# Kernel tuning notes

Measured on AMD Instinct MI355X. Metric: run time of the kernel, lower is better.

## Reference

```python
"""Hybrid autoregressive decoder layer (DEPTH layers, then a final RMSNorm).

Per layer (pre-RMSNorm on every sub-layer, plain residual adds):
  x += 0.5 * SwiGLU_1(rms(x))                        macaron first half-step FFN
  h  = rms(x); [q|k|v|u] = h @ w_in                  one combined input projection
       head group A (8 heads x 64): stick-breaking attention on q,k,v (strictly causal, no softmax, no positions)
       head group B (4 channel groups x 128): causal multi-scale pooling of u (windows 2,4,8,16) minus token,
                                              per-group linear map, per-channel scale
  x += concat(A, B) @ w_out                          one output projection
  x += CrossAttn(rms(x), rms(mem))                   4-head cross-attention into memory tokens
  x += 0.5 * SwiGLU_2(rms(x))                        macaron second half-step FFN
y = rms_final(x)

Inputs:  x   (BATCH, SEQ, D_MODEL) float32
         mem (BATCH, MEM_LEN, D_MODEL) float32
         per-layer parameters stacked on a leading DEPTH axis
Output:  (BATCH, SEQ, D_MODEL) float32
"""
import jax, jax.numpy as jnp
from jax import lax

D_MODEL = 1024
BATCH = 32
SEQ = 2048
DEPTH = 1

MEM_LEN = 256
D_MIX = D_MODEL
SB_HEAD_DIM = 64
SB_WIDTH = D_MIX // 2
SB_HEADS = SB_WIDTH // SB_HEAD_DIM
POOL_WIDTH = D_MIX - SB_WIDTH
POOL_WINDOWS = (2, 4, 8, 16)
POOL_GROUPS = len(POOL_WINDOWS)
POOL_GROUP_DIM = POOL_WIDTH // POOL_GROUPS
IN_COLS = 3 * SB_WIDTH + POOL_WIDTH
Q_BLOCK = 128
MEM_HEADS = 4
MEM_HEAD_DIM = D_MODEL // MEM_HEADS
D_FF = 256 * ((8 * D_MODEL // 3 + 255) // 256)
FFN_RESIDUAL_WEIGHT = 0.5
EPS = 1e-6


def rmsnorm(x, g):
    xf = x.astype(jnp.float32)
    xf = xf * lax.rsqrt(jnp.mean(xf * xf, axis=-1, keepdims=True) + EPS)
    return xf.astype(x.dtype) * g


def swiglu(h, w_gate, w_up, w_down):
    return (jax.nn.silu(h @ w_gate) * (h @ w_up)) @ w_down


def stick_breaking_attention(q, k, v):
    """q, k, v: (B, H, S, Dh). A[t,s] = beta[t,s] * prod_{s<j<t} (1 - beta[t,j]), s < t."""
    S = q.shape[2]
    scale = q.shape[-1] ** -0.5
    outs = []
    for i in range(S // Q_BLOCK):
        q0 = i * Q_BLOCK
        kv_len = q0 + Q_BLOCK
        q_blk = q[:, :, q0:kv_len]
        k_pre = k[:, :, :kv_len]
        v_pre = v[:, :, :kv_len]
        z = jnp.einsum("bhqd,bhkd->bhqk", q_blk, k_pre).astype(jnp.float32) * scale
        q_pos = q0 + jnp.arange(Q_BLOCK)
        k_pos = jnp.arange(kv_len)
        strict = k_pos[None, :] < q_pos[:, None]
        log_rest = jnp.where(strict, jax.nn.log_sigmoid(-z), 0.0)
        suffix = lax.cumsum(log_rest, axis=3, reverse=True) - log_rest
        a = jnp.where(strict, jnp.exp(jax.nn.log_sigmoid(z) + suffix), 0.0)
        outs.append(jnp.einsum("bhqk,bhkd->bhqd", a.astype(v.dtype), v_pre))
    return jnp.concatenate(outs, axis=2)


def causal_multiscale_pool(u):
    """u: (B, S, POOL_WIDTH) -> trailing-window mean per channel group minus the token, (B, S, G, Dg)."""
    B, S, _ = u.shape
    uf = u.astype(jnp.float32).reshape(B, S, POOL_GROUPS, POOL_GROUP_DIM)
    cs = jnp.concatenate([jnp.zeros_like(uf[:, :1]), jnp.cumsum(uf, axis=1)], axis=1)
    pos = jnp.arange(S)
    pooled = []
    for g, w in enumerate(POOL_WINDOWS):
        hi = cs[:, 1:, g]
        lo = cs[:, jnp.maximum(pos + 1 - w, 0), g]
        count = jnp.minimum(pos + 1, w).astype(jnp.float32)
        pooled.append((hi - lo) / count[None, :, None])
    pooled = jnp.stack(pooled, axis=2)
    return (pooled - uf).astype(u.dtype)


def memory_cross_attention(h, mem_n, w_q, w_kv, w_o):
    B, S, _ = h.shape
    M = mem_n.shape[1]
    q = (h @ w_q).reshape(B, S, MEM_HEADS, MEM_HEAD_DIM)
    kv = (mem_n @ w_kv).reshape(B, M, 2, MEM_HEADS, MEM_HEAD_DIM)
    k, v = kv[:, :, 0], kv[:, :, 1]
    s = jnp.einsum("bshd,bmhd->bhsm", q, k).astype(jnp.float32) * (MEM_HEAD_DIM ** -0.5)
    p = jax.nn.softmax(s, axis=-1).astype(v.dtype)
    o = jnp.einsum("bhsm,bmhd->bshd", p, v).reshape(B, S, D_MODEL)
    return o @ w_o


def parallel_head_group_mixer(h, w_in, w_pool, pool_scale, w_out):
    B, S, _ = h.shape
    proj = h @ w_in
    q, k, v, u = jnp.split(proj, [SB_WIDTH, 2 * SB_WIDTH, 3 * SB_WIDTH], axis=-1)
    to_heads = lambda t: t.reshape(B, S, SB_HEADS, SB_HEAD_DIM).transpose(0, 2, 1, 3)
    o_sb = stick_breaking_attention(to_heads(q), to_heads(k), to_heads(v))
    o_sb = o_sb.transpose(0, 2, 1, 3).reshape(B, S, SB_WIDTH)
    pooled = causal_multiscale_pool(u)
    o_pool = jnp.einsum("bsgc,gcd->bsgd", pooled, w_pool).reshape(B, S, POOL_WIDTH) * pool_scale
    return jnp.concatenate([o_sb, o_pool], axis=-1) @ w_out


def setup_inputs(seed: int = 0) -> dict:
    key = jax.random.key(seed)
    ks = jax.random.split(key, 24)

    def dense(k, shape, fan_in):
        return jax.random.normal(k, shape, jnp.float32) * fan_in ** -0.5

    def gain(k, shape):
        return 1.0 + 0.02 * jax.random.normal(k, shape, jnp.float32)

    L, D = DEPTH, D_MODEL
    return {
        "x": jax.random.normal(ks[0], (BATCH, SEQ, D), jnp.float32),
        "mem": jax.random.normal(ks[1], (BATCH, MEM_LEN, D), jnp.float32),
        "ffn1_norm": gain(ks[2], (L, D)),
        "ffn1_w_gate": dense(ks[3], (L, D, D_FF), D),
        "ffn1_w_up": dense(ks[4], (L, D, D_FF), D),
        "ffn1_w_down": dense(ks[5], (L, D_FF, D), D_FF),
        "mix_norm": gain(ks[6], (L, D)),
        "w_in": dense(ks[7], (L, D, IN_COLS), D),
        "w_pool": dense(ks[8], (L, POOL_GROUPS, POOL_GROUP_DIM, POOL_GROUP_DIM), POOL_GROUP_DIM),
        "pool_scale": gain(ks[9], (L, POOL_WIDTH)),
        "w_out": dense(ks[10], (L, D_MIX, D), D_MIX),
        "mem_q_norm": gain(ks[11], (L, D)),
        "mem_kv_norm": gain(ks[12], (L, D)),
        "mem_w_q": dense(ks[13], (L, D, D), D),
        "mem_w_kv": dense(ks[14], (L, D, 2 * D), D),
        "mem_w_o": dense(ks[15], (L, D, D), D),
        "ffn2_norm": gain(ks[16], (L, D)),
        "ffn2_w_gate": dense(ks[17], (L, D, D_FF), D),
        "ffn2_w_up": dense(ks[18], (L, D, D_FF), D),
        "ffn2_w_down": dense(ks[19], (L, D_FF, D), D_FF),
        "final_norm": gain(ks[20], (D,)),
    }


def reference(x, mem, ffn1_norm, ffn1_w_gate, ffn1_w_up, ffn1_w_down, mix_norm, w_in, w_pool,
              pool_scale, w_out, mem_q_norm, mem_kv_norm, mem_w_q, mem_w_kv, mem_w_o,
              ffn2_norm, ffn2_w_gate, ffn2_w_up, ffn2_w_down, final_norm):
    for l in range(DEPTH):
        x = x + FFN_RESIDUAL_WEIGHT * swiglu(rmsnorm(x, ffn1_norm[l]), ffn1_w_gate[l], ffn1_w_up[l], ffn1_w_down[l])
        x = x + parallel_head_group_mixer(rmsnorm(x, mix_norm[l]), w_in[l], w_pool[l], pool_scale[l], w_out[l])
        x = x + memory_cross_attention(rmsnorm(x, mem_q_norm[l]), rmsnorm(mem, mem_kv_norm[l]),
                                       mem_w_q[l], mem_w_kv[l], mem_w_o[l])
        x = x + FFN_RESIDUAL_WEIGHT * swiglu(rmsnorm(x, ffn2_norm[l]), ffn2_w_gate[l], ffn2_w_up[l], ffn2_w_down[l])
    return rmsnorm(x, final_norm)
```

## Files before the change

kernel.hip:

```cpp
#include <hip/hip_runtime.h>
#include <hip/hip_cooperative_groups.h>
#include <cstdio>
#include <cstdint>
namespace cg = cooperative_groups;

#ifndef MK_LAUNCHES_PER_PHASE
#define MK_LAUNCHES_PER_PHASE 0
#endif

constexpr int BATCH = 32, SEQ = 2048, DM = 1024, T = BATCH * SEQ, DFF = 2816, MEM = 256, TM = BATCH * MEM;
constexpr int INC = 2048;
constexpr float LOG2E = 1.4426950408889634f;
constexpr float C2_SB = 0.125f * LOG2E;
constexpr float C2_MEM = 0.0625f * LOG2E;
constexpr float EPS = 1e-6f;

#define LAS __attribute__((address_space(3)))
typedef unsigned short bf16_t;
typedef short bf16x8 __attribute__((ext_vector_type(8)));
typedef short s16x4 __attribute__((ext_vector_type(4)));
typedef float f32x4 __attribute__((ext_vector_type(4)));
typedef float f32x16 __attribute__((ext_vector_type(16)));
typedef unsigned u32x4 __attribute__((ext_vector_type(4)));
typedef unsigned u32x2 __attribute__((ext_vector_type(2)));

__device__ __forceinline__ unsigned cvt_pk_bf16(float lo, float hi) { unsigned r; asm volatile("v_cvt_pk_bf16_f32 %0, %1, %2" : "=v"(r) : "v"(lo), "v"(hi)); return r; }
__device__ __forceinline__ float bf_lo(unsigned w) { return __uint_as_float(w << 16); }
__device__ __forceinline__ float bf_hi(unsigned w) { return __uint_as_float(w & 0xffff0000u); }
__device__ __forceinline__ float wave_sum(float v) {
#pragma unroll
    for (int o = 1; o < 64; o <<= 1) v += __shfl_xor(v, o);
    return v;
}
__device__ __forceinline__ float dot4(f32x4 v) { return (v[0] * v[0] + v[1] * v[1]) + (v[2] * v[2] + v[3] * v[3]); }
__device__ __forceinline__ float rstd4(f32x4 a) { return __builtin_amdgcn_rsqf(((a[0] + a[1]) + (a[2] + a[3])) * (1.f / DM) + EPS); }

namespace pg8 {
constexpr int BM = 256, BK = 64, HALF = 128, HTB = HALF * BK * 2, STAGE_BYTES = 8 * HTB, NXCD = 8, WGM = 8;
__host__ __device__ __forceinline__ int lds_byte(int r, int c) { const int st = (r >> 4) * 2 + (c >> 5), rr = r & 15, cc = c & 31, ob = rr * 64 + cc * 2; return st * 1024 + (ob ^ (((ob >> 9) & 1) << 5)); }
__host__ __device__ __forceinline__ void stage_rc(int b, int& R, int& C) { const int st = b / 1024, sb = b % 1024, swz = sb ^ (((sb >> 9) & 1) << 5); R = (st >> 1) * 16 + swz / 64; C = (st & 1) * 32 + (swz % 64) / 2; }
__host__ __device__ __forceinline__ int perm32(int rho) { const int n = rho >> 4, i = rho & 15; return 8 * (i >> 2) + 4 * n + (i & 3); }

struct Unit { int pm, pn; };
struct Gemm { const bf16_t* A; const bf16_t* Bt; int lda, ldb, K; long a_pm, a_pn, b_pn, b_pb; int pn_shift; long b_ph;
    __device__ __forceinline__ const char* abase(const Unit& u) const { return (const char*)A + (size_t)u.pm * a_pm + (size_t)(u.pn >> pn_shift) * a_pn; }
    __device__ __forceinline__ const char* bbase(const Unit& u) const { return (const char*)Bt + (size_t)(u.pn & ((1 << pn_shift) - 1)) * b_pn + (size_t)(u.pn >> pn_shift) * b_ph + (size_t)(u.pm >> 3) * b_pb; } };

struct StaticOrder {
    int nM, nN, nwg, G, c, rev;
// ... 21 lines not shown
}
typedef float f32x2 __attribute__((ext_vector_type(2)));
struct EpiSwiGLU {
    bf16_t* O; const float* ssq;
    __device__ __forceinline__ void operator()(const f32x4 (&acc)[2][2][4][2], const Unit& u, int wr, int wc, int fr, int fq, LAS unsigned char* scr) const {
        const int row0 = u.pm * BM + wr * 64 + fr, col0 = u.pn * HALF + wc * 32 + 8 * fq;
        float rsv[2][4]; panel_rstd(ssq, scr, u.pm, wr, fr, rsv);
#pragma unroll
        for (int ai = 0; ai < 2; ++ai)
#pragma unroll
            for (int m = 0; m < 4; ++m) {
                const int row = row0 + ai * HALF + m * 16; const float rs = rsv[ai][m], rs2 = rs * rs, ce = -rs * LOG2E; unsigned w[4];
#pragma unroll
                for (int n = 0; n < 2; ++n)
#pragma unroll
                    for (int j = 0; j < 4; j += 2) {
                        const f32x2 g = {acc[ai][0][m][n][j], acc[ai][0][m][n][j + 1]}, up = {acc[ai][1][m][n][j], acc[ai][1][m][n][j + 1]};
                        const f32x2 t = g * ce; f32x2 d; d.x = __builtin_amdgcn_exp2f(t.x); d.y = __builtin_amdgcn_exp2f(t.y); d = d + 1.0f;
                        f32x2 r; r.x = __builtin_amdgcn_rcpf(d.x); r.y = __builtin_amdgcn_rcpf(d.y);
                        const f32x2 o = (g * up) * (r * rs2); w[n * 2 + (j >> 1)] = cvt_pk_bf16(o.x, o.y); }
                *(u32x4*)(O + (size_t)row * DFF + col0) = (u32x4){w[0], w[1], w[2], w[3]}; }
    }
};
struct EpiResid {
    bf16_t* R; float* ssq; float alpha;
    __device__ __forceinline__ void operator()(const f32x4 (&acc)[2][2][4][2], const Unit& u, int wr, int wc, int fr, int fq, LAS unsigned char* scr) const {
        const int row0 = u.pm * BM + wr * 64 + fr, col0 = u.pn * BM + wc * 32 + 8 * fq;
        LAS float* tab = (LAS float*)scr;
        u32x4 bv[2][4][2];
#pragma unroll
        for (int ai = 0; ai < 2; ++ai)
#pragma unroll
            for (int m = 0; m < 4; ++m)
#pragma unroll
                for (int bj = 0; bj < 2; ++bj) bv[ai][m][bj] = *(const u32x4*)(R + (size_t)(row0 + ai * HALF + m * 16) * DM + col0 + bj * HALF);
#pragma unroll
        for (int ai = 0; ai < 2; ++ai)
#pragma unroll
            for (int m = 0; m < 4; ++m) {
                const int row = row0 + ai * HALF + m * 16; float s = 0.f;
#pragma unroll
                for (int bj = 0; bj < 2; ++bj) { const u32x4 b = bv[ai][m][bj];
                    const f32x4 b0 = {bf_lo(b.x), bf_hi(b.x), bf_lo(b.y), bf_hi(b.y)}, b1 = {bf_lo(b.z), bf_hi(b.z), bf_lo(b.w), bf_hi(b.w)};
                    const f32x4 v0 = b0 + acc[ai][bj][m][0] * alpha, v1 = b1 + acc[ai][bj][m][1] * alpha;
                    u32x4 w; w.x = cvt_pk_bf16(v0[0], v0[1]); w.y = cvt_pk_bf16(v0[2], v0[3]); w.z = cvt_pk_bf16(v1[0], v1[1]); w.w = cvt_pk_bf16(v1[2], v1[3]);
                    *(u32x4*)(R + (size_t)row * DM + col0 + bj * HALF) = w;
                    s += dot4(v0) + dot4(v1); }
                s += __shfl_xor(s, 16); s += __shfl_xor(s, 32); if (fq == 0) tab[(ai * HALF + wr * 64 + m * 16 + fr) * 4 + wc] = s;
            }
        asm volatile("s_waitcnt lgkmcnt(0)" ::: "memory"); __builtin_amdgcn_s_barrier(); asm volatile("" ::: "memory");
        const int t = threadIdx.x;
        if (t < BM) { const f32x4 v = *(const LAS f32x4*)(tab + t * 4); ssq[(size_t)(u.pm * BM + t) * 4 + u.pn] = (v[0] + v[1]) + (v[2] + v[3]); }
    }
};
struct EpiScale {
    bf16_t* O; int ldc; const float* ssq; long pm_stride, pn_stride; int pn_shift; long ph_stride;
    __device__ __forceinline__ void operator()(const f32x4 (&acc)[2][2][4][2], const Unit& u, int wr, int wc, int fr, int fq, LAS unsigned char* scr) const {
        const int lr0 = wr * 64 + fr, lc0 = wc * 32 + 8 * fq;
        bf16_t* Ot = O + (size_t)u.pm * pm_stride + (size_t)(u.pn & ((1 << pn_shift) - 1)) * pn_stride + (size_t)(u.pn >> pn_shift) * ph_stride;
        float rsv[2][4];
        if (ssq) panel_rstd(ssq, scr, u.pm, wr, fr, rsv);
        else {
#pragma unroll
            for (int ai = 0; ai < 2; ++ai)
#pragma unroll
                for (int m = 0; m < 4; ++m) rsv[ai][m] = 1.0f; }
#pragma unroll
        for (int ai = 0; ai < 2; ++ai)
#pragma unroll
            for (int m = 0; m < 4; ++m) {
                const int lr = lr0 + ai * HALF + m * 16; const float rs = rsv[ai][m];
#pragma unroll
                for (int bj = 0; bj < 2; ++bj) { const f32x4 v0 = acc[ai][bj][m][0] * rs, v1 = acc[ai][bj][m][1] * rs;
                    u32x4 w; w.x = cvt_pk_bf16(v0[0], v0[1]); w.y = cvt_pk_bf16(v0[2], v0[3]); w.z = cvt_pk_bf16(v1[0], v1[1]); w.w = cvt_pk_bf16(v1[2], v1[3]);
                    *(u32x4*)(Ot + (size_t)lr * ldc + lc0 + bj * HALF) = w; } }
    }
};
struct EpiSoftmax {
    bf16_t* P; const float* ssq;
    __device__ __forceinline__ void operator()(f32x4 (&acc)[2][2][4][2], const Unit& u, int wr, int wc, int fr, int fq, LAS unsigned char* scr) const {
        LAS float* tab = (LAS float*)scr;
        LAS float* tab2 = (LAS float*)(scr + 6144);
        float rsv[2][4]; panel_rstd(ssq, scr, u.pm, wr, fr, rsv);
#pragma unroll
        for (int ai = 0; ai < 2; ++ai)
#pragma unroll
            for (int m = 0; m < 4; ++m) {
                float mx = -3.0e38f; const float rs = rsv[ai][m];
#pragma unroll
                for (int bj = 0; bj < 2; ++bj)
#pragma unroll
                    for (int n = 0; n < 2; ++n) { acc[ai][bj][m][n] = acc[ai][bj][m][n] * rs; const f32x4 x = acc[ai][bj][m][n]; mx = fmaxf(mx, fmaxf(fmaxf(x[0], x[1]), fmaxf(x[2], x[3]))); }
                mx = fmaxf(mx, __shfl_xor(mx, 16)); mx = fmaxf(mx, __shfl_xor(mx, 32));
                if (fq == 0) tab[(ai * HALF + wr * 64 + m * 16 + fr) * 4 + wc] = mx;
            }
        asm volatile("s_waitcnt lgkmcnt(0)" ::: "memory"); __builtin_amdgcn_s_barrier(); asm volatile("" ::: "memory");
#pragma unroll
        for (int ai = 0; ai < 2; ++ai)
#pragma unroll
            for (int m = 0; m < 4; ++m) {
                const int lr = ai * HALF + wr * 64 + m * 16 + fr;
                const f32x4 t = *(const LAS f32x4*)(tab + lr * 4); const float mx = fmaxf(fmaxf(t[0], t[1]), fmaxf(t[2], t[3])); float sm = 0.f;
#pragma unroll
                for (int bj = 0; bj < 2; ++bj)
#pragma unroll
                    for (int n = 0; n < 2; ++n) { f32x4 v;
#pragma unroll
                        for (int j = 0; j < 4; ++j) v[j] = __builtin_amdgcn_exp2f(acc[ai][bj][m][n][j] - mx);
                        acc[ai][bj][m][n] = v; sm += (v[0] + v[1]) + (v[2] + v[3]); }
                sm += __shfl_xor(sm, 16); sm += __shfl_xor(sm, 32); if (fq == 0) tab2[lr * 4 + wc] = sm;
            }
        asm volatile("s_waitcnt lgkmcnt(0)" ::: "memory"); __builtin_amdgcn_s_barrier(); asm volatile("" ::: "memory");
        const int row0 = u.pm * BM + wr * 64 + fr, col0 = u.pn * BM + wc * 32 + 8 * fq;
#pragma unroll
        for (int ai = 0; ai < 2; ++ai)
#pragma unroll
            for (int m = 0; m < 4; ++m) {
                const int lr = ai * HALF + wr * 64 + m * 16 + fr, row = row0 + ai * HALF + m * 16;
                const f32x4 t = *(const LAS f32x4*)(tab2 + lr * 4); const float inv = 1.0f / ((t[0] + t[1]) + (t[2] + t[3]));
#pragma unroll
                for (int bj = 0; bj < 2; ++bj) { const f32x4 v0 = acc[ai][bj][m][0] * inv, v1 = acc[ai][bj][m][1] * inv;
                    u32x4 w; w.x = cvt_pk_bf16(v0[0], v0[1]); w.y = cvt_pk_bf16(v0[2], v0[3]); w.z = cvt_pk_bf16(v1[0], v1[1]); w.w = cvt_pk_bf16(v1[2], v1[3]);
                    *(u32x4*)(P + (size_t)row * DM + col0 + bj * HALF) = w; } }
    }
};

template <class Epi, int ESTORES = 0>
__device__ __forceinline__ void gemm_phase(LAS unsigned char* lds, LAS unsigned char* scr, const Gemm g, const StaticOrder& S, const Epi& E) {
    const int tid = threadIdx.x, wid = __builtin_amdgcn_readfirstlane(tid >> 6), lane = tid & 63, wr = wid >> 2, wc = wid & 3, fr = lane & 15, fq = lane >> 4;
    const int K = g.K, nt = K / BK;
    unsigned voffA[2], voffB[2];
#pragma unroll
    for (int i = 0; i < 2; ++i) { int R, C; stage_rc(tid * 16 + i * 8192, R, C); const int Rb = (R & ~31) + perm32(R & 31);
        voffA[i] = (unsigned)(R * g.lda + C) * 2u; voffB[i] = (unsigned)(Rb * g.ldb + C) * 2u; }
    const size_t kstep = (size_t)(BK * 2);
    const size_t hstepA = (size_t)HALF * g.lda * 2, hstepB = (size_t)HALF * g.ldb * 2;
    const unsigned ldsw = (unsigned)wid * 1024u; const unsigned ldsbase = (unsigned)(size_t)lds;
    const int aoff = lds_byte(wr * 64 + fr, fq * 8), boff = lds_byte(wc * 32 + fr, fq * 8);
#define PG8_SA(b, h) (((b) * 2 + (h)) * HTB)
#define PG8_SB(b, h) ((4 + (b) * 2 + (h)) * HTB)
#define PG8_STAGE(bufoff, gbase, voff) do { _Pragma("unroll") for (int _i = 0; _i < 2; ++_i) { unsigned _keep; \
        asm volatile("s_mov_b32 %0, m0\n\ts_mov_b32 m0, %3\n\ts_nop 0\n\tglobal_load_lds_dwordx4 %1, %2\n\ts_mov_b32 m0, %0" \
            : "=&s"(_keep) : "v"((voff)[_i]), "s"((const char*)(gbase)), "s"((unsigned)(ldsbase + (bufoff) + ldsw + _i * 8192)) : "memory"); } } while (0)
#define PG8_LDA(dst, b, h) do { _Pragma("unroll") for (int m = 0; m < 4; ++m) _Pragma("unroll") for (int k = 0; k < 2; ++k) dst[m][k] = *(const LAS bf16x8*)(lds + PG8_SA(b, h) + aoff + m * 2048 + k * 1024); } while (0)
#define PG8_LDB(dst, b, h) do { _Pragma("unroll") for (int n = 0; n < 2; ++n) _Pragma("unroll") for (int k = 0; k < 2; ++k) dst[n][k] = *(const LAS bf16x8*)(lds + PG8_SB(b, h) + boff + n * 2048 + k * 1024); } while (0)
#define PG8_MMA(ai, bj, At, Bt) do { __builtin_amdgcn_s_setprio(1); _Pragma("unroll") for (int m = 0; m < 4; ++m) _Pragma("unroll") for (int n = 0; n < 2; ++n) _Pragma("unroll") for (int k = 0; k < 2; ++k) \
        acc[ai][bj][m][n] = __builtin_amdgcn_mfma_f32_16x16x32_bf16(Bt[n][k], At[m][k], acc[ai][bj][m][n], 0, 0, 0); __builtin_amdgcn_s_setprio(0); } while (0)
#define PG8_WAIT_V(n) asm volatile("s_waitcnt vmcnt(" #n ")" ::: "memory")
#define PG8_WAIT_L(n) asm volatile("s_waitcnt lgkmcnt(" #n ")" ::: "memory")
#define PG8_BAR __builtin_amdgcn_s_barrier()
#define PG8_SCHED __builtin_amdgcn_sched_barrier(0)
    Unit cur, nxt; int ui = 0;
    if (!S.next(0, cur)) return;
    if (tid == 0) *(volatile LAS int*)(scr + 5120) = -1;
    f32x4 acc[2][2][4][2];
#pragma unroll
    for (int a = 0; a < 2; ++a)
#pragma unroll
        for (int b = 0; b < 2; ++b)
#pragma unroll
            for (int m = 0; m < 4; ++m)
#pragma unroll
                for (int n = 0; n < 2; ++n) acc[a][b][m][n] = (f32x4){0.f, 0.f, 0.f, 0.f};
    bf16x8 At[4][2], B0[2][2], B1[2][2];
    const char* cA = g.abase(cur);
    const char* cB = g.bbase(cur);
    PG8_STAGE(PG8_SB(0, 0), cB, voffB); PG8_STAGE(PG8_SB(0, 1), cB + hstepB, voffB); PG8_STAGE(PG8_SA(0, 0), cA, voffA); PG8_STAGE(PG8_SA(0, 1), cA + hstepA, voffA);
    if (wr == 1) PG8_BAR;
    PG8_WAIT_V(2); PG8_BAR;
    PG8_STAGE(PG8_SB(1, 0), cB + kstep, voffB); PG8_STAGE(PG8_SA(1, 0), cA + kstep, voffA); PG8_STAGE(PG8_SB(1, 1), cB + hstepB + kstep, voffB);
    PG8_WAIT_V(6); PG8_BAR;
    for (;;) {
        const bool has_next = S.next(ui + 1, nxt);
        const char* nA = has_next ? g.abase(nxt) : cA;
        const char* nB = has_next ? g.bbase(nxt) : cB;
#define PG8_TRIP(W) do { \
            const bool last = (t == nt - 2); \
            const char* a1 = cA + (size_t)(t + 1) * kstep; \
            const char* a2 = last ? nA : cA + (size_t)(t + 2) * kstep; const char* b2 = last ? nB : cB + (size_t)(t + 2) * kstep; \
            const char* a3 = a2 + kstep; const char* b3 = b2 + kstep; \
            PG8_LDB(B0, 0, 0); PG8_LDB(B1, 0, 1); PG8_SCHED; PG8_LDA(At, 0, 0); PG8_STAGE(PG8_SA(1, 1), a1 + hstepA, voffA); \
            PG8_WAIT_V(W); PG8_WAIT_L(0); PG8_BAR; PG8_MMA(0, 0, At, B0); PG8_MMA(0, 1, At, B1); PG8_BAR; PG8_SCHED; \
            PG8_LDA(At, 0, 1); PG8_STAGE(PG8_SB(0, 0), b2, voffB); PG8_STAGE(PG8_SB(0, 1), b2 + hstepB, voffB); PG8_STAGE(PG8_SA(0, 0), a2, voffA); \
            PG8_WAIT_V(W); PG8_WAIT_L(0); PG8_BAR; PG8_MMA(1, 0, At, B0); PG8_MMA(1, 1, At, B1); PG8_BAR; PG8_SCHED; \
            PG8_LDB(B0, 1, 0); PG8_LDB(B1, 1, 1); PG8_SCHED; PG8_LDA(At, 1, 0); PG8_STAGE(PG8_SA(0, 1), a2 + hstepA, voffA); \
            PG8_WAIT_V(8); PG8_WAIT_L(0); PG8_BAR; PG8_MMA(0, 0, At, B0); PG8_MMA(0, 1, At, B1); PG8_BAR; PG8_SCHED; \
            PG8_LDA(At, 1, 1); PG8_STAGE(PG8_SB(1, 0), b3, voffB); PG8_STAGE(PG8_SB(1, 1), b3 + hstepB, voffB); PG8_STAGE(PG8_SA(1, 0), a3, voffA); \
            PG8_WAIT_V(8); PG8_WAIT_L(0); PG8_BAR; PG8_MMA(1, 0, At, B0); PG8_MMA(1, 1, At, B1); PG8_BAR; PG8_SCHED; } while (0)
        int t = 0;
        if (ESTORES > 0 && ui > 0) { if constexpr (ESTORES == 8) PG8_TRIP(16); else if constexpr (ESTORES == 16) PG8_TRIP(24); else if constexpr (ESTORES == 32) PG8_TRIP(40); t = 2; }
        for (; t < nt; t += 2) PG8_TRIP(8);
#undef PG8_TRIP
        if (wr == 0) PG8_BAR;
        { int fr_o = fr, fq_o = fq; asm volatile("" : "+v"(fr_o), "+v"(fq_o));
          E(acc, cur, wr, wc, fr_o, fq_o, scr); }
        if (!has_next) break;
#pragma unroll
        for (int a = 0; a < 2; ++a)
#pragma unroll
            for (int b = 0; b < 2; ++b)
#pragma unroll
                for (int m = 0; m < 4; ++m)
#pragma unroll
                    for (int n = 0; n < 2; ++n) acc[a][b][m][n] = (f32x4){0.f, 0.f, 0.f, 0.f};
        cur = nxt; cA = nA; cB = nB; ++ui;
        if (wr == 1) PG8_BAR;
    }
    PG8_WAIT_V(0);
    PG8_BAR;
#undef PG8_SA
#undef PG8_SB
#undef PG8_STAGE
#undef PG8_LDA
#undef PG8_LDB
#undef PG8_MMA
#undef PG8_WAIT_V
#undef PG8_WAIT_L
#undef PG8_BAR
#undef PG8_SCHED
}
}

namespace sb {
constexpr int PITCH = INC;
constexpr int SLOTB = 8192, LDS_K = 0, LDS_V = 2 * SLOTB, LDS_FLAG = 4 * SLOTB, LDS_OST = LDS_FLAG + 256, LDS_BYTES = LDS_OST + 8 * 4096;
constexpr float DONE_THR = -150.0f;
typedef LAS const char* lds_cptr;
typedef short v4i16_t __attribute__((ext_vector_type(4)));
__device__ __forceinline__ int crow(int r, int hi) { return (r & 3) + 8 * (r >> 2) + 4 * hi; }
__device__ __forceinline__ void glds16(const void* gsrc, unsigned lds_dst) { unsigned keep;
    asm volatile("s_mov_b32 %0, m0\n\ts_mov_b32 m0, %2\n\ts_nop 0\n\tglobal_load_lds_dwordx4 %1, off\n\ts_mov_b32 m0, %0" : "=&s"(keep) : "v"(gsrc), "s"(lds_dst) : "memory"); }
__device__ __forceinline__ s16x4 vtr(lds_cptr p) { return __builtin_bit_cast(s16x4, __builtin_amdgcn_ds_read_tr16_b64_v4i16((LAS v4i16_t*)p)); }
__device__ __forceinline__ float xhalf(float v, int hi) {
    auto rr = __builtin_amdgcn_permlane32_swap(__float_as_uint(v), __float_as_uint(v), false, false);
    return __uint_as_float(hi ? rr[0] : rr[1]);
}
#define SB_WAIT_BAR(N) asm volatile("s_waitcnt vmcnt(" #N ") lgkmcnt(0)\n\ts_barrier" ::: "memory")

// ... 168 lines not shown
            xb_add(&bar[XB_XGEN(b.x)], 1u);
            asm volatile("s_waitcnt vmcnt(0)" ::: "memory");
        } else {
            XB_SPIN(xb_ld(&bar[XB_XGEN(b.x)]) == gen, bar);
            __builtin_amdgcn_fence(__ATOMIC_ACQUIRE, "agent");
            asm volatile("s_waitcnt vmcnt(0)" ::: "memory");
        }
    }
    __syncthreads();
}

constexpr size_t MiB = 1u << 20;
constexpr size_t WS_WGU1 = 1 * MiB, WS_WD1 = 12 * MiB, WS_WIN = 18 * MiB, WS_WOUT = 22 * MiB, WS_WQ = 24 * MiB, WS_WKV = 26 * MiB, WS_WO = 30 * MiB,
                 WS_WGU2 = 32 * MiB, WS_WD2 = 43 * MiB;
constexpr size_t WS_SSQ = 50 * MiB, WS_LSUM = 54 * MiB;
constexpr size_t WS_MEMN = 58 * MiB, WS_KM = 74 * MiB, WS_VT = 90 * MiB;
constexpr size_t WS_RB = 106 * MiB;
constexpr size_t WS_BIG = 234 * MiB;
constexpr size_t WS_PROJ = WS_BIG, WS_MIX = WS_BIG + 256 * MiB, WS_QM = WS_BIG, WS_PS = WS_BIG + 128 * MiB, WS_OM = WS_MIX;
constexpr size_t WS_KQT = WS_BIG + 384 * MiB, WS_VWOT = WS_KQT + 64 * MiB;
constexpr size_t WS_END = WS_VWOT + 64 * MiB;
static_assert(WS_WGU1 + (size_t)2 * DFF * DM * 2 <= WS_WD1 && WS_WD1 + (size_t)DM * DFF * 2 <= WS_WIN && WS_WGU2 + (size_t)2 * DFF * DM * 2 <= WS_WD2 && WS_WD2 + (size_t)DM * DFF * 2 <= WS_SSQ, "ws map");
static_assert((size_t)T * DFF * 2 <= 384 * MiB, "act fits");

constexpr int RING_BYTES = 131072, SCR_OFF = RING_BYTES, XBST_OFF = 143360, LDS_BYTES = 147456;
constexpr int NPHASE = 11;

struct Args { const float* in[21]; float* out; unsigned char* ws; int ph_lo, ph_hi; };

template <int W> __device__ __forceinline__ void pool_item(const bf16_t* __restrict__ y, bf16_t* __restrict__ o, int pos0) {
    u32x4 R[W - 1 + 16];
#pragma unroll
    for (int i = 0; i < W - 1; ++i) { const int d = W - 1 - i; R[i] = (pos0 - d >= 0) ? *(const u32x4*)(y - (ptrdiff_t)d * INC) : (u32x4){0u, 0u, 0u, 0u}; }
#pragma unroll
    for (int tt = 0; tt < 16; ++tt) R[W - 1 + tt] = *(const u32x4*)(y + (size_t)tt * INC);
    float sum[8];
#pragma unroll
    for (int e = 0; e < 8; ++e) sum[e] = 0.f;
#pragma unroll
    for (int i = 0; i < W - 1; ++i) { const u32x4 v = R[i];
        sum[0] += bf_lo(v.x); sum[1] += bf_hi(v.x); sum[2] += bf_lo(v.y); sum[3] += bf_hi(v.y); sum[4] += bf_lo(v.z); sum[5] += bf_hi(v.z); sum[6] += bf_lo(v.w); sum[7] += bf_hi(v.w); }
#pragma unroll
    for (int tt = 0; tt < 16; ++tt) { const u32x4 v = R[W - 1 + tt];
        const float cur[8] = {bf_lo(v.x), bf_hi(v.x), bf_lo(v.y), bf_hi(v.y), bf_lo(v.z), bf_hi(v.z), bf_lo(v.w), bf_hi(v.w)};
        const int pos = pos0 + tt; const float inv = 1.0f / (float)(pos + 1 < W ? pos + 1 : W); float r[8];
#pragma unroll
        for (int e = 0; e < 8; ++e) { sum[e] += cur[e]; r[e] = sum[e] * inv - cur[e]; }
        u32x4 wv; wv.x = cvt_pk_bf16(r[0], r[1]); wv.y = cvt_pk_bf16(r[2], r[3]); wv.z = cvt_pk_bf16(r[4], r[5]); wv.w = cvt_pk_bf16(r[6], r[7]);
        *(u32x4*)(o + (size_t)tt * DM) = wv;
// ... 12 lines not shown
    const int c = lane & 7;
#pragma unroll
    for (int j = 0; j < 4; ++j) { const int n = (lane >> 3) + 8 * j; const LAS float* s = scr + (8 * c) * 33 + n;
        u32x4 o; o.x = cvt_pk_bf16(s[0 * 33], s[1 * 33]); o.y = cvt_pk_bf16(s[2 * 33], s[3 * 33]); o.z = cvt_pk_bf16(s[4 * 33], s[5 * 33]); o.w = cvt_pk_bf16(s[6 * 33], s[7 * 33]);
        *(u32x4*)(WT + (size_t)(drow0 + n) * K + k0 + 8 * c) = o; }
    asm volatile("s_waitcnt lgkmcnt(0)" ::: "memory");
}

__global__ void __launch_bounds__(512, 2) fwd_megakernel(Args args) {
    extern __shared__ __attribute__((aligned(16))) unsigned char lds[];
    LAS unsigned char* ldsl = (LAS unsigned char*)lds;
    const int tid = threadIdx.x, lane = tid & 63, wave = __builtin_amdgcn_readfirstlane(tid >> 6);
    const int G = gridDim.x, bx = blockIdx.x;
    const int gw = bx * 8 + wave, NGW = G * 8;
    unsigned char* ws = args.ws;
    const float* x = args.in[0]; const float* mem = args.in[1];
    float* out = args.out;
    bf16_t* Wgu1 = (bf16_t*)(ws + WS_WGU1); bf16_t* Wd1 = (bf16_t*)(ws + WS_WD1); bf16_t* Win = (bf16_t*)(ws + WS_WIN); bf16_t* Wout = (bf16_t*)(ws + WS_WOUT);
    bf16_t* Wq = (bf16_t*)(ws + WS_WQ); bf16_t* Wkv = (bf16_t*)(ws + WS_WKV); bf16_t* Wo = (bf16_t*)(ws + WS_WO); bf16_t* Wgu2 = (bf16_t*)(ws + WS_WGU2); bf16_t* Wd2 = (bf16_t*)(ws + WS_WD2);
    float* ssq = (float*)(ws + WS_SSQ);
    bf16_t* memn = (bf16_t*)(ws + WS_MEMN); bf16_t* KV = (bf16_t*)(ws + WS_KM);
    bf16_t* KqT = (bf16_t*)(ws + WS_KQT); bf16_t* VWoT = (bf16_t*)(ws + WS_VWOT);
    bf16_t* Rb = (bf16_t*)(ws + WS_RB); bf16_t* act = (bf16_t*)(ws + WS_BIG); bf16_t* proj = (bf16_t*)(ws + WS_PROJ); bf16_t* mix = (bf16_t*)(ws + WS_MIX);
    bf16_t* Ps = (bf16_t*)(ws + WS_PS);
    const int lo = args.ph_lo, hi = args.ph_hi;
    cg::grid_group grid = cg::this_grid();
#define IN(k) (lo <= (k) && (k) < hi)
    unsigned* barw = (unsigned*)ws;
    unsigned* readyw = barw + 4096;
    constexpr unsigned READY_MAGIC = 0x600DF00Du;
    volatile LAS unsigned* xbst = (volatile LAS unsigned*)(ldsl + XBST_OFF);
    if (tid < 4) xbst[tid] = 0u;
    __syncthreads();
    if (lo < 0) grid.sync();
    if (bx == 0) {
        for (int i = tid; i < XCD_BAR_WORDS; i += 512) barw[i] = 0u;
        __threadfence(); __syncthreads();
        if (tid == 0) { __builtin_amdgcn_fence(__ATOMIC_RELEASE, "agent"); asm volatile("s_waitcnt vmcnt(0)" ::: "memory"); __hip_atomic_store(readyw, READY_MAGIC, __ATOMIC_RELAXED, __HIP_MEMORY_SCOPE_AGENT); }
    }
    XcdBarrier xbar; xbar.bar = barw; xbar.x = 0; xbar.st = xbst;
#define SEAM(k) do { if (IN(k) && IN((k) + 1)) { if ((k) == 0) { \
        if (tid == 0) { unsigned sp_ = 0; while (__hip_atomic_load(readyw, __ATOMIC_RELAXED, __HIP_MEMORY_SCOPE_AGENT) != READY_MAGIC) { __builtin_amdgcn_s_sleep(1); if (++sp_ > (1u << 22)) break; } \
            __builtin_amdgcn_fence(__ATOMIC_ACQUIRE, "agent"); asm volatile("s_waitcnt vmcnt(0)" ::: "memory"); } \
        __syncthreads(); xbar = xcd_barrier_post(barw, xbst); } \
        xcd_barrier(xbar); } } while (0)
#ifndef PROBE_DUP
#define PROBE_DUP 0
// ... 87 lines not shown
    SEAM(2);
    if (IN(3)) REP(3) {
        {   pg8::Gemm g{Rb, Win, DM, DM, DM, (long)256 * DM * 2, 0, (long)256 * DM * 2, 0, 30, 0}; pg8::StaticOrder S; S.init(T, INC, G, bx, 1);
            pg8::EpiScale E{proj, INC, ssq, (long)256 * INC, 256, 30, 0};
            pg8::gemm_phase<pg8::EpiScale, 16>(ldsl, ldsl + SCR_OFF, g, S, E); }
        {
            pg8::Gemm g{memn, Wkv, DM, DM, DM, (long)256 * DM * 2, 0, (long)256 * DM * 2, 0, 30, 0}; pg8::StaticOrder S; S.init(TM, 2 * DM, G, bx);
            pg8::EpiScale E{KV, 2 * DM, nullptr, (long)256 * 2 * DM, 256, 30, 0};
            pg8::gemm_phase<pg8::EpiScale, 16>(ldsl, ldsl + SCR_OFF, g, S, E); }
    }
    SEAM(3);
    if (IN(4)) REP(4) {
        for (int u = bx; u < BATCH * 2 * 16; u += G) {
            const int i = u >> 8, xcd = u & 7, l = (u >> 3) & 31, qb2 = ((l & 15) + 5 * i) & 15, bh2 = (xcd + 8 * i) * 2 + (l >> 4);
            sb::sb_unit8(bh2 >> 1, bh2 & 1, qb2, proj, mix, (char*)lds, (volatile LAS unsigned*)(ldsl + SCR_OFF)); }
        for (int item = gw; item < (T / 64) * 4; item += NGW) {
            const int g = item & 3, t0 = (item >> 2) * 64 + (lane >> 4) * 16, c0 = g * 128 + (lane & 15) * 8;
            const bf16_t* y = proj + (size_t)t0 * INC + 1536 + c0; bf16_t* o = mix + (size_t)t0 * DM + 512 + c0; const int pos0 = t0 & (SEQ - 1);
            if (g == 0) pool_item<2>(y, o, pos0); else if (g == 1) pool_item<4>(y, o, pos0); else if (g == 2) pool_item<8>(y, o, pos0); else pool_item<16>(y, o, pos0);
        }
        __syncthreads();
        {
            pg8::Gemm g{KV, Wq, 2 * DM, DM, 256, (long)256 * 2 * DM * 2, 256 * 2, (long)256 * DM * 2, 0, 2, 256 * 2}; pg8::StaticOrder S; S.init(TM, 4 * DM, G, bx);
            pg8::EpiScale E{KqT, DM, nullptr, (long)DM * DM, 256, 2, (long)256 * DM};
            pg8::gemm_phase<pg8::EpiScale, 16>(ldsl, ldsl + SCR_OFF, g, S, E); }
        {
            pg8::Gemm g{Wo, KV + DM, DM, 2 * DM, 256, (long)256 * DM * 2, 256 * 2, (long)256 * 2 * DM * 2, 0, 5, 256 * 2}; pg8::StaticOrder S; S.init(DM, 4 * TM, G, bx);
            pg8::EpiScale E{VWoT, DM, nullptr, (long)256 * DM, (long)DM * DM, 5, 256};
            pg8::gemm_phase<pg8::EpiScale, 16>(ldsl, ldsl + SCR_OFF, g, S, E); }
    }
    SEAM(4);
    if (IN(5)) {
        pg8::Gemm g{mix, Wout, DM, DM, DM, (long)256 * DM * 2, 0, (long)256 * DM * 2, 0, 30, 0}; pg8::StaticOrder S; S.init(T, DM, G, bx, 1);
        pg8::EpiResid E{Rb, ssq, 1.0f};
        pg8::gemm_phase<pg8::EpiResid, 32>(ldsl, ldsl + SCR_OFF, g, S, E);
    }
    SEAM(5);
    if (IN(6)) REP(6) {
        pg8::Gemm g{Rb, KqT, DM, DM, DM, (long)256 * DM * 2, 0, 0, (long)DM * DM * 2, 0, (long)256 * DM * 2}; pg8::StaticOrder S; S.init(T, DM, G, bx);
        pg8::EpiSoftmax E{Ps, ssq};
        pg8::gemm_phase<pg8::EpiSoftmax, 16>(ldsl, ldsl + SCR_OFF, g, S, E);
    }
    SEAM(6);
    if (IN(7)) {
        pg8::Gemm g{Ps, VWoT, DM, DM, DM, (long)256 * DM * 2, 0, (long)256 * DM * 2, (long)DM * DM * 2, 30, 0}; pg8::StaticOrder S; S.init(T, DM, G, bx, 1);
        pg8::EpiResid E{Rb, ssq, 1.0f};
        pg8::gemm_phase<pg8::EpiResid, 32>(ldsl, ldsl + SCR_OFF, g, S, E);
    }
    SEAM(7);
    if (IN(8)) REP(8) {
        pg8::Gemm g{Rb, Wgu2, DM, DM, DM, (long)256 * DM * 2, 0, (long)256 * DM * 2, 0, 30, 0}; pg8::StaticOrder S; S.init(T, 2 * DFF, G, bx);
        pg8::EpiSwiGLU E{act, ssq};
        pg8::gemm_phase<pg8::EpiSwiGLU, 8>(ldsl, ldsl + SCR_OFF, g, S, E);
    }
    SEAM(8);
    if (IN(9)) {
        pg8::Gemm g{act, Wd2, DFF, DFF, DFF, (long)256 * DFF * 2, 0, (long)256 * DFF * 2, 0, 30, 0}; pg8::StaticOrder S; S.init(T, DM, G, bx, 1);
        pg8::EpiResid E{Rb, ssq, 0.5f};
        pg8::gemm_phase<pg8::EpiResid, 32>(ldsl, ldsl + SCR_OFF, g, S, E);
    }
    SEAM(9);
    if (IN(10)) {
        const f32x4* gr = (const f32x4*)args.in[20]; f32x4 g0[2], g1[2];
#pragma unroll
        for (int j = 0; j < 2; ++j) { g0[j] = gr[(lane + 64 * j) * 2]; g1[j] = gr[(lane + 64 * j) * 2 + 1]; }
        for (int m0 = gw * 8; m0 < T; m0 += NGW * 8) {
            u32x4 v[8][2]; f32x4 sq[8];
#pragma unroll
            for (int r = 0; r < 8; ++r) { const u32x4* xr = (const u32x4*)(Rb + (size_t)(m0 + r) * DM) + lane; v[r][0] = xr[0]; v[r][1] = xr[64]; sq[r] = *(const f32x4*)(ssq + (size_t)(m0 + r) * 4); }
#pragma unroll
// ... 38 lines not shown
```

Baseline: 3.117 ms.

## Run cross-attention score and value GEMMs in FP8 with scaled MFMA

Switches the cross-attention path (folded Q·K^T and P·(V·Wo) GEMMs) from bf16 to fp8 operands. The residual epilogue also writes an fp8 copy of x, and the K/V precompute epilogues emit fp8 with fixed scale factors. The softmax epilogue writes fp8 probabilities scaled by 256. The GEMM loop uses the 16x16x128 f8f6f4 scaled MFMA, which is meant to halve operand bandwidth and double matrix throughput for these two phases. This costs accuracy, relies on hand-picked static scales that could overflow or underflow, and drops epilogue-overlap (ESTORES=0) for these phases.

```diff
diff --git a/kernel.hip b/kernel.hip
--- a/kernel.hip
+++ b/kernel.hip
@@ -14,6 +14,7 @@
 constexpr float C2_SB = 0.125f * LOG2E;
 constexpr float C2_MEM = 0.0625f * LOG2E;
 constexpr float EPS = 1e-6f;
+constexpr long X8_FROM_RB = (long)(234 + 128 + 64 - 106) * 1048576;
 
 #define LAS __attribute__((address_space(3)))
 typedef unsigned short bf16_t;
@@ -23,8 +24,10 @@
 typedef float f32x16 __attribute__((ext_vector_type(16)));
 typedef unsigned u32x4 __attribute__((ext_vector_type(4)));
 typedef unsigned u32x2 __attribute__((ext_vector_type(2)));
+typedef int v8i32 __attribute__((ext_vector_type(8)));
 
 __device__ __forceinline__ unsigned cvt_pk_bf16(float lo, float hi) { unsigned r; asm volatile("v_cvt_pk_bf16_f32 %0, %1, %2" : "=v"(r) : "v"(lo), "v"(hi)); return r; }
+__device__ __forceinline__ unsigned pk4_fp8(float a, float b, float c, float d) { int w = 0; w = __builtin_amdgcn_cvt_pk_fp8_f32(a, b, w, false); w = __builtin_amdgcn_cvt_pk_fp8_f32(c, d, w, true); return (unsigned)w; }
 __device__ __forceinline__ float bf_lo(unsigned w) { return __uint_as_float(w << 16); }
 __device__ __forceinline__ float bf_hi(unsigned w) { return __uint_as_float(w & 0xffff0000u); }
 __device__ __forceinline__ float wave_sum(float v) {
@@ -92,7 +95,7 @@
                 *(u32x4*)(O + (size_t)row * DFF + col0) = (u32x4){w[0], w[1], w[2], w[3]}; }
     }
 };
-struct EpiResid {
+template <bool W8> struct EpiResidT {
     bf16_t* R; float* ssq; float alpha;
     __device__ __forceinline__ void operator()(const f32x4 (&acc)[2][2][4][2], const Unit& u, int wr, int wc, int fr, int fq, LAS unsigned char* scr) const {
         const int row0 = u.pm * BM + wr * 64 + fr, col0 = u.pn * BM + wc * 32 + 8 * fq;
@@ -115,6 +118,7 @@
                     const f32x4 v0 = b0 + acc[ai][bj][m][0] * alpha, v1 = b1 + acc[ai][bj][m][1] * alpha;
                     u32x4 w; w.x = cvt_pk_bf16(v0[0], v0[1]); w.y = cvt_pk_bf16(v0[2], v0[3]); w.z = cvt_pk_bf16(v1[0], v1[1]); w.w = cvt_pk_bf16(v1[2], v1[3]);
                     *(u32x4*)(R + (size_t)row * DM + col0 + bj * HALF) = w;
+                    if constexpr (W8) *(u32x2*)((unsigned char*)R + X8_FROM_RB + (size_t)row * DM + col0 + bj * HALF) = (u32x2){pk4_fp8(v0[0], v0[1], v0[2], v0[3]), pk4_fp8(v1[0], v1[1], v1[2], v1[3])};
                     s += dot4(v0) + dot4(v1); }
                 s += __shfl_xor(s, 16); s += __shfl_xor(s, 32); if (fq == 0) tab[(ai * HALF + wr * 64 + m * 16 + fr) * 4 + wc] = s;
             }
@@ -123,7 +127,7 @@
         if (t < BM) { const f32x4 v = *(const LAS f32x4*)(tab + t * 4); ssq[(size_t)(u.pm * BM + t) * 4 + u.pn] = (v[0] + v[1]) + (v[2] + v[3]); }
     }
 };
-struct EpiScale {
+template <bool W8, int F8S = 1> struct EpiScaleT {
     bf16_t* O; int ldc; const float* ssq; long pm_stride, pn_stride; int pn_shift; long ph_stride;
     __device__ __forceinline__ void operator()(const f32x4 (&acc)[2][2][4][2], const Unit& u, int wr, int wc, int fr, int fq, LAS unsigned char* scr) const {
         const int lr0 = wr * 64 + fr, lc0 = wc * 32 + 8 * fq;
@@ -142,12 +146,16 @@
                 const int lr = lr0 + ai * HALF + m * 16; const float rs = rsv[ai][m];
 #pragma unroll
                 for (int bj = 0; bj < 2; ++bj) { const f32x4 v0 = acc[ai][bj][m][0] * rs, v1 = acc[ai][bj][m][1] * rs;
-                    u32x4 w; w.x = cvt_pk_bf16(v0[0], v0[1]); w.y = cvt_pk_bf16(v0[2], v0[3]); w.z = cvt_pk_bf16(v1[0], v1[1]); w.w = cvt_pk_bf16(v1[2], v1[3]);
-                    *(u32x4*)(Ot + (size_t)lr * ldc + lc0 + bj * HALF) = w; } }
+                    if constexpr (W8) { const f32x4 y0 = v0 * (float)F8S, y1 = v1 * (float)F8S;
+                        *(u32x2*)((unsigned char*)O + (size_t)u.pm * pm_stride + (size_t)(u.pn & ((1 << pn_shift) - 1)) * pn_stride + (size_t)(u.pn >> pn_shift) * ph_stride + (size_t)lr * ldc + lc0 + bj * HALF) =
+                            (u32x2){pk4_fp8(y0[0], y0[1], y0[2], y0[3]), pk4_fp8(y1[0], y1[1], y1[2], y1[3])}; }
+                    else { u32x4 w; w.x = cvt_pk_bf16(v0[0], v0[1]); w.y = cvt_pk_bf16(v0[2], v0[3]); w.z = cvt_pk_bf16(v1[0], v1[1]); w.w = cvt_pk_bf16(v1[2], v1[3]);
+                        *(u32x4*)(Ot + (size_t)lr * ldc + lc0 + bj * HALF) = w; } } }
     }
 };
+typedef EpiResidT<false> EpiResid; typedef EpiResidT<true> EpiResid8; typedef EpiScaleT<false> EpiScale; typedef EpiScaleT<true, 64> EpiScale8K; typedef EpiScaleT<true, 4> EpiScale8V;
 struct EpiSoftmax {
-    bf16_t* P; const float* ssq;
+    unsigned char* P; const float* ssq;
     __device__ __forceinline__ void operator()(f32x4 (&acc)[2][2][4][2], const Unit& u, int wr, int wc, int fr, int fq, LAS unsigned char* scr) const {
         LAS float* tab = (LAS float*)scr;
         LAS float* tab2 = (LAS float*)(scr + 6144);
@@ -156,7 +164,7 @@
         for (int ai = 0; ai < 2; ++ai)
 #pragma unroll
             for (int m = 0; m < 4; ++m) {
-                float mx = -3.0e38f; const float rs = rsv[ai][m];
+                float mx = -3.0e38f; const float rs = rsv[ai][m] * (1.0f / 64.0f);
 #pragma unroll
                 for (int bj = 0; bj < 2; ++bj)
 #pragma unroll
@@ -187,35 +195,36 @@
 #pragma unroll
             for (int m = 0; m < 4; ++m) {
                 const int lr = ai * HALF + wr * 64 + m * 16 + fr, row = row0 + ai * HALF + m * 16;
-                const f32x4 t = *(const LAS f32x4*)(tab2 + lr * 4); const float inv = 1.0f / ((t[0] + t[1]) + (t[2] + t[3]));
+                const f32x4 t = *(const LAS f32x4*)(tab2 + lr * 4); const float inv = 256.0f / ((t[0] + t[1]) + (t[2] + t[3]));
 #pragma unroll
                 for (int bj = 0; bj < 2; ++bj) { const f32x4 v0 = acc[ai][bj][m][0] * inv, v1 = acc[ai][bj][m][1] * inv;
-                    u32x4 w; w.x = cvt_pk_bf16(v0[0], v0[1]); w.y = cvt_pk_bf16(v0[2], v0[3]); w.z = cvt_pk_bf16(v1[0], v1[1]); w.w = cvt_pk_bf16(v1[2], v1[3]);
-                    *(u32x4*)(P + (size_t)row * DM + col0 + bj * HALF) = w; } }
+                    *(u32x2*)(P + (size_t)row * DM + col0 + bj * HALF) = (u32x2){pk4_fp8(v0[0], v0[1], v0[2], v0[3]), pk4_fp8(v1[0], v1[1], v1[2], v1[3])}; } }
     }
 };
 
-template <class Epi, int ESTORES = 0>
+template <class Epi, int ESTORES = 0, bool F8 = false>
 __device__ __forceinline__ void gemm_phase(LAS unsigned char* lds, LAS unsigned char* scr, const Gemm g, const StaticOrder& S, const Epi& E) {
     const int tid = threadIdx.x, wid = __builtin_amdgcn_readfirstlane(tid >> 6), lane = tid & 63, wr = wid >> 2, wc = wid & 3, fr = lane & 15, fq = lane >> 4;
     const int K = g.K, nt = K / BK;
-    unsigned voffA[2], voffB[2];
-#pragma unroll
-    for (int i = 0; i < 2; ++i) { int R, C; stage_rc(tid * 16 + i * 8192, R, C); const int Rb = (R & ~31) + perm32(R & 31);
-        voffA[i] = (unsigned)(R * g.lda + C) * 2u; voffB[i] = (unsigned)(Rb * g.ldb + C) * 2u; }
+    unsigned voffA, voffB;
+    { int R, C; stage_rc(tid * 16, R, C); const int Rb = (R & ~31) + perm32(R & 31); voffA = (unsigned)(R * g.lda + C) * 2u; voffB = (unsigned)(Rb * g.ldb + C) * 2u; }
+    const size_t dA = (size_t)64 * g.lda * 2, dB = (size_t)64 * g.ldb * 2;
     const size_t kstep = (size_t)(BK * 2);
     const size_t hstepA = (size_t)HALF * g.lda * 2, hstepB = (size_t)HALF * g.ldb * 2;
     const unsigned ldsw = (unsigned)wid * 1024u; const unsigned ldsbase = (unsigned)(size_t)lds;
     const int aoff = lds_byte(wr * 64 + fr, fq * 8), boff = lds_byte(wc * 32 + fr, fq * 8);
 #define PG8_SA(b, h) (((b) * 2 + (h)) * HTB)
 #define PG8_SB(b, h) ((4 + (b) * 2 + (h)) * HTB)
-#define PG8_STAGE(bufoff, gbase, voff) do { _Pragma("unroll") for (int _i = 0; _i < 2; ++_i) { unsigned _keep; \
+#define PG8_STAGE(bufoff, gbase, voff, dlt) do { _Pragma("unroll") for (int _i = 0; _i < 2; ++_i) { unsigned _keep; \
         asm volatile("s_mov_b32 %0, m0\n\ts_mov_b32 m0, %3\n\ts_nop 0\n\tglobal_load_lds_dwordx4 %1, %2\n\ts_mov_b32 m0, %0" \
-            : "=&s"(_keep) : "v"((voff)[_i]), "s"((const char*)(gbase)), "s"((unsigned)(ldsbase + (bufoff) + ldsw + _i * 8192)) : "memory"); } } while (0)
+            : "=&s"(_keep) : "v"(voff), "s"((const char*)(gbase) + _i * (dlt)), "s"((unsigned)(ldsbase + (bufoff) + ldsw + _i * 8192)) : "memory"); } } while (0)
 #define PG8_LDA(dst, b, h) do { _Pragma("unroll") for (int m = 0; m < 4; ++m) _Pragma("unroll") for (int k = 0; k < 2; ++k) dst[m][k] = *(const LAS bf16x8*)(lds + PG8_SA(b, h) + aoff + m * 2048 + k * 1024); } while (0)
 #define PG8_LDB(dst, b, h) do { _Pragma("unroll") for (int n = 0; n < 2; ++n) _Pragma("unroll") for (int k = 0; k < 2; ++k) dst[n][k] = *(const LAS bf16x8*)(lds + PG8_SB(b, h) + boff + n * 2048 + k * 1024); } while (0)
-#define PG8_MMA(ai, bj, At, Bt) do { __builtin_amdgcn_s_setprio(1); _Pragma("unroll") for (int m = 0; m < 4; ++m) _Pragma("unroll") for (int n = 0; n < 2; ++n) _Pragma("unroll") for (int k = 0; k < 2; ++k) \
-        acc[ai][bj][m][n] = __builtin_amdgcn_mfma_f32_16x16x32_bf16(Bt[n][k], At[m][k], acc[ai][bj][m][n], 0, 0, 0); __builtin_amdgcn_s_setprio(0); } while (0)
+#define PG8_CAT(x) __builtin_bit_cast(v8i32, __builtin_shufflevector(x[0], x[1], 0, 1, 2, 3, 4, 5, 6, 7, 8, 9, 10, 11, 12, 13, 14, 15))
+#define PG8_MMA(ai, bj, At, Bt) do { __builtin_amdgcn_s_setprio(1); _Pragma("unroll") for (int m = 0; m < 4; ++m) _Pragma("unroll") for (int n = 0; n < 2; ++n) { \
+        if constexpr (F8) acc[ai][bj][m][n] = __builtin_amdgcn_mfma_scale_f32_16x16x128_f8f6f4(PG8_CAT(Bt[n]), PG8_CAT(At[m]), acc[ai][bj][m][n], 0, 0, 0, 0x7f7f7f7f, 0, 0x7f7f7f7f); \
+        else { _Pragma("unroll") for (int k = 0; k < 2; ++k) acc[ai][bj][m][n] = __builtin_amdgcn_mfma_f32_16x16x32_bf16(Bt[n][k], At[m][k], acc[ai][bj][m][n], 0, 0, 0); } } \
+        __builtin_amdgcn_s_setprio(0); } while (0)
 #define PG8_WAIT_V(n) asm volatile("s_waitcnt vmcnt(" #n ")" ::: "memory")
 #define PG8_WAIT_L(n) asm volatile("s_waitcnt lgkmcnt(" #n ")" ::: "memory")
 #define PG8_BAR __builtin_amdgcn_s_barrier()
@@ -235,10 +244,10 @@
     bf16x8 At[4][2], B0[2][2], B1[2][2];
     const char* cA = g.abase(cur);
     const char* cB = g.bbase(cur);
-    PG8_STAGE(PG8_SB(0, 0), cB, voffB); PG8_STAGE(PG8_SB(0, 1), cB + hstepB, voffB); PG8_STAGE(PG8_SA(0, 0), cA, voffA); PG8_STAGE(PG8_SA(0, 1), cA + hstepA, voffA);
+    PG8_STAGE(PG8_SB(0, 0), cB, voffB, dB); PG8_STAGE(PG8_SB(0, 1), cB + hstepB, voffB, dB); PG8_STAGE(PG8_SA(0, 0), cA, voffA, dA); PG8_STAGE(PG8_SA(0, 1), cA + hstepA, voffA, dA);
     if (wr == 1) PG8_BAR;
     PG8_WAIT_V(2); PG8_BAR;
-    PG8_STAGE(PG8_SB(1, 0), cB + kstep, voffB); PG8_STAGE(PG8_SA(1, 0), cA + kstep, voffA); PG8_STAGE(PG8_SB(1, 1), cB + hstepB + kstep, voffB);
+    PG8_STAGE(PG8_SB(1, 0), cB + kstep, voffB, dB); PG8_STAGE(PG8_SA(1, 0), cA + kstep, voffA, dA); PG8_STAGE(PG8_SB(1, 1), cB + hstepB + kstep, voffB, dB);
     PG8_WAIT_V(6); PG8_BAR;
     for (;;) {
         const bool has_next = S.next(ui + 1, nxt);
@@ -249,13 +258,13 @@
             const char* a1 = cA + (size_t)(t + 1) * kstep; \
             const char* a2 = last ? nA : cA + (size_t)(t + 2) * kstep; const char* b2 = last ? nB : cB + (size_t)(t + 2) * kstep; \
             const char* a3 = a2 + kstep; const char* b3 = b2 + kstep; \
-            PG8_LDB(B0, 0, 0); PG8_LDB(B1, 0, 1); PG8_SCHED; PG8_LDA(At, 0, 0); PG8_STAGE(PG8_SA(1, 1), a1 + hstepA, voffA); \
+            PG8_LDB(B0, 0, 0); PG8_LDB(B1, 0, 1); PG8_SCHED; PG8_LDA(At, 0, 0); PG8_STAGE(PG8_SA(1, 1), a1 + hstepA, voffA, dA); \
             PG8_WAIT_V(W); PG8_WAIT_L(0); PG8_BAR; PG8_MMA(0, 0, At, B0); PG8_MMA(0, 1, At, B1); PG8_BAR; PG8_SCHED; \
-            PG8_LDA(At, 0, 1); PG8_STAGE(PG8_SB(0, 0), b2, voffB); PG8_STAGE(PG8_SB(0, 1), b2 + hstepB, voffB); PG8_STAGE(PG8_SA(0, 0), a2, voffA); \
+            PG8_LDA(At, 0, 1); PG8_STAGE(PG8_SB(0, 0), b2, voffB, dB); PG8_STAGE(PG8_SB(0, 1), b2 + hstepB, voffB, dB); PG8_STAGE(PG8_SA(0, 0), a2, voffA, dA); \
             PG8_WAIT_V(W); PG8_WAIT_L(0); PG8_BAR; PG8_MMA(1, 0, At, B0); PG8_MMA(1, 1, At, B1); PG8_BAR; PG8_SCHED; \
-            PG8_LDB(B0, 1, 0); PG8_LDB(B1, 1, 1); PG8_SCHED; PG8_LDA(At, 1, 0); PG8_STAGE(PG8_SA(0, 1), a2 + hstepA, voffA); \
+            PG8_LDB(B0, 1, 0); PG8_LDB(B1, 1, 1); PG8_SCHED; PG8_LDA(At, 1, 0); PG8_STAGE(PG8_SA(0, 1), a2 + hstepA, voffA, dA); \
             PG8_WAIT_V(8); PG8_WAIT_L(0); PG8_BAR; PG8_MMA(0, 0, At, B0); PG8_MMA(0, 1, At, B1); PG8_BAR; PG8_SCHED; \
-            PG8_LDA(At, 1, 1); PG8_STAGE(PG8_SB(1, 0), b3, voffB); PG8_STAGE(PG8_SB(1, 1), b3 + hstepB, voffB); PG8_STAGE(PG8_SA(1, 0), a3, voffA); \
+            PG8_LDA(At, 1, 1); PG8_STAGE(PG8_SB(1, 0), b3, voffB, dB); PG8_STAGE(PG8_SB(1, 1), b3 + hstepB, voffB, dB); PG8_STAGE(PG8_SA(1, 0), a3, voffA, dA); \
             PG8_WAIT_V(8); PG8_WAIT_L(0); PG8_BAR; PG8_MMA(1, 0, At, B0); PG8_MMA(1, 1, At, B1); PG8_BAR; PG8_SCHED; } while (0)
         int t = 0;
         if (ESTORES > 0 && ui > 0) { if constexpr (ESTORES == 8) PG8_TRIP(16); else if constexpr (ESTORES == 16) PG8_TRIP(24); else if constexpr (ESTORES == 32) PG8_TRIP(40); t = 2; }
@@ -284,6 +293,7 @@
 #undef PG8_LDA
 #undef PG8_LDB
 #undef PG8_MMA
+#undef PG8_CAT
 #undef PG8_WAIT_V
 #undef PG8_WAIT_L
 #undef PG8_BAR
@@ -498,9 +508,11 @@
 constexpr size_t WS_END = WS_VWOT + 64 * MiB;
 static_assert(WS_WGU1 + (size_t)2 * DFF * DM * 2 <= WS_WD1 && WS_WD1 + (size_t)DM * DFF * 2 <= WS_WIN && WS_WGU2 + (size_t)2 * DFF * DM * 2 <= WS_WD2 && WS_WD2 + (size_t)DM * DFF * 2 <= WS_SSQ, "ws map");
 static_assert((size_t)T * DFF * 2 <= 384 * MiB, "act fits");
+static_assert((long)(WS_PS + 64 * MiB) - (long)WS_RB == X8_FROM_RB, "X8_FROM_RB");
 
 constexpr int RING_BYTES = 131072, SCR_OFF = RING_BYTES, XBST_OFF = 143360, LDS_BYTES = 147456;
 constexpr int NPHASE = 11;
+constexpr float F8_SK = 64.0f, F8_SV = 4.0f;
 
 struct Args { const float* in[21]; float* out; unsigned char* ws; int ph_lo, ph_hi; };
 
@@ -559,7 +571,7 @@
     bf16_t* memn = (bf16_t*)(ws + WS_MEMN); bf16_t* KV = (bf16_t*)(ws + WS_KM);
     bf16_t* KqT = (bf16_t*)(ws + WS_KQT); bf16_t* VWoT = (bf16_t*)(ws + WS_VWOT);
     bf16_t* Rb = (bf16_t*)(ws + WS_RB); bf16_t* act = (bf16_t*)(ws + WS_BIG); bf16_t* proj = (bf16_t*)(ws + WS_PROJ); bf16_t* mix = (bf16_t*)(ws + WS_MIX);
-    bf16_t* Ps = (bf16_t*)(ws + WS_PS);
+    unsigned char* Ps8 = ws + WS_PS; unsigned char* X8 = ws + WS_PS + 64 * MiB; (void)F8_SK;
     const int lo = args.ph_lo, hi = args.ph_hi;
     cg::grid_group grid = cg::this_grid();
 #define IN(k) (lo <= (k) && (k) < hi)
@@ -693,30 +705,30 @@
         __syncthreads();
         {
             pg8::Gemm g{KV, Wq, 2 * DM, DM, 256, (long)256 * 2 * DM * 2, 256 * 2, (long)256 * DM * 2, 0, 2, 256 * 2}; pg8::StaticOrder S; S.init(TM, 4 * DM, G, bx);
-            pg8::EpiScale E{KqT, DM, nullptr, (long)DM * DM, 256, 2, (long)256 * DM};
-            pg8::gemm_phase<pg8::EpiScale, 16>(ldsl, ldsl + SCR_OFF, g, S, E); }
+            pg8::EpiScale8K E{KqT, DM, nullptr, (long)DM * DM, 256, 2, (long)256 * DM};
+            pg8::gemm_phase<pg8::EpiScale8K, 16>(ldsl, ldsl + SCR_OFF, g, S, E); }
         {
             pg8::Gemm g{Wo, KV + DM, DM, 2 * DM, 256, (long)256 * DM * 2, 256 * 2, (long)256 * 2 * DM * 2, 0, 5, 256 * 2}; pg8::StaticOrder S; S.init(DM, 4 * TM, G, bx);
-            pg8::EpiScale E{VWoT, DM, nullptr, (long)256 * DM, (long)DM * DM, 5, 256};
-            pg8::gemm_phase<pg8::EpiScale, 16>(ldsl, ldsl + SCR_OFF, g, S, E); }
+            pg8::EpiScale8V E{VWoT, DM, nullptr, (long)256 * DM, (long)DM * DM, 5, 256};
+            pg8::gemm_phase<pg8::EpiScale8V, 16>(ldsl, ldsl + SCR_OFF, g, S, E); }
     }
     SEAM(4);
     if (IN(5)) {
         pg8::Gemm g{mix, Wout, DM, DM, DM, (long)256 * DM * 2, 0, (long)256 * DM * 2, 0, 30, 0}; pg8::StaticOrder S; S.init(T, DM, G, bx, 1);
-        pg8::EpiResid E{Rb, ssq, 1.0f};
-        pg8::gemm_phase<pg8::EpiResid, 32>(ldsl, ldsl + SCR_OFF, g, S, E);
+        pg8::EpiResid8 E{Rb, ssq, 1.0f};
+        pg8::gemm_phase<pg8::EpiResid8, 32>(ldsl, ldsl + SCR_OFF, g, S, E);
     }
     SEAM(5);
     if (IN(6)) REP(6) {
-        pg8::Gemm g{Rb, KqT, DM, DM, DM, (long)256 * DM * 2, 0, 0, (long)DM * DM * 2, 0, (long)256 * DM * 2}; pg8::StaticOrder S; S.init(T, DM, G, bx);
-        pg8::EpiSoftmax E{Ps, ssq};
-        pg8::gemm_phase<pg8::EpiSoftmax, 16>(ldsl, ldsl + SCR_OFF, g, S, E);
+        pg8::Gemm g{(const bf16_t*)X8, (const bf16_t*)KqT, DM / 2, DM / 2, DM / 2, (long)256 * DM, 0, 0, (long)DM * DM, 0, (long)256 * DM}; pg8::StaticOrder S; S.init(T, DM, G, bx);
+        pg8::EpiSoftmax E{Ps8, ssq};
+        pg8::gemm_phase<pg8::EpiSoftmax, 0, true>(ldsl, ldsl + SCR_OFF, g, S, E);
     }
     SEAM(6);
     if (IN(7)) {
-        pg8::Gemm g{Ps, VWoT, DM, DM, DM, (long)256 * DM * 2, 0, (long)256 * DM * 2, (long)DM * DM * 2, 30, 0}; pg8::StaticOrder S; S.init(T, DM, G, bx, 1);
-        pg8::EpiResid E{Rb, ssq, 1.0f};
-        pg8::gemm_phase<pg8::EpiResid, 32>(ldsl, ldsl + SCR_OFF, g, S, E);
+        pg8::Gemm g{(const bf16_t*)Ps8, (const bf16_t*)VWoT, DM / 2, DM / 2, DM / 2, (long)256 * DM, 0, (long)256 * DM, (long)DM * DM, 30, 0}; pg8::StaticOrder S; S.init(T, DM, G, bx, 1);
+        pg8::EpiResid E{Rb, ssq, 1.0f / (256.0f * F8_SV)};
+        pg8::gemm_phase<pg8::EpiResid, 0, true>(ldsl, ldsl + SCR_OFF, g, S, E);
     }
     SEAM(7);
     if (IN(8)) REP(8) {
```

Result: faster. 3.003 ms (-3.7%).
